# Performance work log

Measured on AMD Instinct MI355X. Metric: run time of the kernel, lower is better.

The kernel has to match this reference:

```python
"""Hybrid diffusion / flow-matching backbone: DEPTH interleaved layers over latent tokens with an un-noised context prefix.

Layer l uses token mixer (l mod 2): 0 = windowed grouped-query attention with a learned per-head sink logit,
QK-norm and 2-D axial rotary positions (latent queries see a +-128 token band plus all context keys in one softmax);
1 = short gated convolution y = W_out(B * conv3(C * v)). Every layer is followed by a gated ConvFFN
(depthwise width-3 convolution on the gate branch before SiLU). Every sub-layer is pre-RMSNorm + adaLN
(shift, scale, gate from SiLU(c) for latent tokens, SiLU(c_ctx) for context tokens, same per-layer linear map).
Context tokens pass through the same weights, read only context tokens, and carry no position.

Inputs:  x (BATCH, SEQ, D_MODEL), c (BATCH, D_MODEL), ctx (BATCH, CTX_LEN, D_MODEL), c_ctx (D_MODEL,), weights.
Output:  latent stream (BATCH, SEQ, D_MODEL).
"""
import jax, jax.numpy as jnp
from jax import lax

D_MODEL = 2048
BATCH = 1
SEQ = 8192
DEPTH = 4

GRID_W = 64
CTX_LEN = 256
N_MIXERS = 2
HEAD_DIM = 128
N_HEADS = D_MODEL // HEAD_DIM
N_KV_HEADS = N_HEADS // 4
GROUP = N_HEADS // N_KV_HEADS
D_Q = N_HEADS * HEAD_DIM
D_KV = N_KV_HEADS * HEAD_DIM
WINDOW = 128
BLOCK = 128
ROPE_PAIRS = HEAD_DIM // 4
ROPE_BASE = 10000.0
CONV_W = 3
D_FF = ((8 * D_MODEL // 3 + 255) // 256) * 256
N_ATTN_LAYERS = (DEPTH + N_MIXERS - 1) // N_MIXERS
N_CONV_LAYERS = DEPTH // N_MIXERS
EPS = 1e-6
NEG_INF = -1e30


def rms_norm(x):
    xf = x.astype(jnp.float32)
    return (xf * lax.rsqrt(jnp.mean(xf * xf, axis=-1, keepdims=True) + EPS)).astype(x.dtype)


def modulate(x, shift, scale):
    return rms_norm(x) * (1 + scale) + shift


def adaln(cond_act, w, b):
    return jnp.split(cond_act @ w + b, 6, axis=-1)


def dwconv3(x, w):
    xp = jnp.pad(x, ((0, 0), (1, 1), (0, 0)))
    return xp[:, :-2] * w[0] + xp[:, 1:-1] * w[1] + xp[:, 2:] * w[2]


def rope_tables(n):
    rows = n // GRID_W
    row = jnp.repeat(jnp.arange(rows), GRID_W).astype(jnp.float32)
    col = jnp.tile(jnp.arange(GRID_W), rows).astype(jnp.float32)
    inv = ROPE_BASE ** (-jnp.arange(ROPE_PAIRS, dtype=jnp.float32) / ROPE_PAIRS)
    ang = jnp.stack([row[:, None] * inv, col[:, None] * inv], axis=1)
    ang = jnp.broadcast_to(ang[:, :, None, :], (n, 2, 2, ROPE_PAIRS)).reshape(n, HEAD_DIM)
    return jnp.cos(ang), jnp.sin(ang)


def apply_rope(x, cos, sin):
    xf = x.astype(jnp.float32)
    xr = xf.reshape(*x.shape[:-1], 2, 2, ROPE_PAIRS)
    rot = jnp.stack([-xr[..., 1, :], xr[..., 0, :]], axis=-2).reshape(x.shape)
    return (xf * cos[:, None, :] + rot * sin[:, None, :]).astype(x.dtype)


def band_mask(n):
    nb = n // BLOCK
    qi = jnp.arange(BLOCK)[None, :, None]
    kk = jnp.arange(3 * BLOCK)[None, None, :]
    blk = jnp.arange(nb)[:, None, None]
    kpos = blk * BLOCK - BLOCK + kk
    rel = qi - kk + BLOCK
    return (jnp.abs(rel) <= WINDOW) & (kpos >= 0) & (kpos < n)


def sink_softmax(s, sink):
    m = jnp.maximum(jnp.max(s, axis=-1, keepdims=True), sink)
    e = jnp.exp(s - m)
    return e / (jnp.sum(e, axis=-1, keepdims=True) + jnp.exp(sink - m))


def project_q(h, w_q, gain):
    q = (h @ w_q).reshape(*h.shape[:-1], N_HEADS, HEAD_DIM)
    return rms_norm(q) * gain


def project_kv(h, w_kv, gain):
    k, v = jnp.split(h @ w_kv, 2, axis=-1)
    k = rms_norm(k.reshape(*h.shape[:-1], N_KV_HEADS, HEAD_DIM)) * gain
    v = v.reshape(*h.shape[:-1], N_KV_HEADS, HEAD_DIM)
    return k, v


def attention_mixer(h_x, h_c, w_qkv, w_o, q_gain, k_gain, sink, cos, sin, mask, need_ctx):
    b, n, _ = h_x.shape
    nb = n // BLOCK
    scale = HEAD_DIM ** -0.5
    w_q, w_kv = w_qkv[:, :D_Q], w_qkv[:, D_Q:]
    q = apply_rope(project_q(h_x, w_q, q_gain), cos, sin)
    k, v = project_kv(h_x, w_kv, k_gain)
    k = apply_rope(k, cos, sin)
    kc, vc = project_kv(h_c, w_kv, k_gain)
    sink_f = sink.astype(jnp.float32).reshape(N_KV_HEADS, GROUP)

    qb = q.reshape(b, nb, BLOCK, N_KV_HEADS, GROUP, HEAD_DIM)
    pad = ((0, 0), (BLOCK, BLOCK), (0, 0), (0, 0))
    kp = jnp.pad(k, pad).reshape(b, nb + 2, BLOCK, N_KV_HEADS, HEAD_DIM)
    vp = jnp.pad(v, pad).reshape(b, nb + 2, BLOCK, N_KV_HEADS, HEAD_DIM)
    kb = jnp.concatenate([kp[:, :-2], kp[:, 1:-1], kp[:, 2:]], axis=2)
    vb = jnp.concatenate([vp[:, :-2], vp[:, 1:-1], vp[:, 2:]], axis=2)
    s_loc = jnp.einsum('bnqhgd,bnkhd->bhgnqk', qb, kb).astype(jnp.float32) * scale
    s_loc = jnp.where(mask, s_loc, NEG_INF)
    s_ctx = jnp.einsum('bnqhgd,bkhd->bhgnqk', qb, kc).astype(jnp.float32) * scale
    p = sink_softmax(jnp.concatenate([s_loc, s_ctx], axis=-1),
                     sink_f[None, :, :, None, None, None]).astype(v.dtype)
    o = (jnp.einsum('bhgnqk,bnkhd->bnqhgd', p[..., :3 * BLOCK], vb)
         + jnp.einsum('bhgnqk,bkhd->bnqhgd', p[..., 3 * BLOCK:], vc))
    out_x = o.reshape(b, n, D_Q) @ w_o

    out_c = None
    if need_ctx:
        l = h_c.shape[1]
        qc = project_q(h_c, w_q, q_gain).reshape(b, l, N_KV_HEADS, GROUP, HEAD_DIM)
        s_c = jnp.einsum('bqhgd,bkhd->bhgqk', qc, kc).astype(jnp.float32) * scale
        p_c = sink_softmax(s_c, sink_f[None, :, :, None, None]).astype(vc.dtype)
        oc = jnp.einsum('bhgqk,bkhd->bqhgd', p_c, vc)
        out_c = oc.reshape(b, l, D_Q) @ w_o
    return out_x, out_c


def short_conv_mixer(h, w_in, conv_w, w_out):
    gate_b, gate_c, val = jnp.split(h @ w_in, 3, axis=-1)
    return (gate_b * dwconv3(gate_c * val, conv_w)) @ w_out


def conv_ffn(h, w_up, conv_w, conv_b, w_down):
    gate, val = jnp.split(h @ w_up, 2, axis=-1)
    gate = dwconv3(gate, conv_w) + conv_b
    return (jax.nn.silu(gate) * val) @ w_down


def setup_inputs(seed: int = 0) -> dict:
    key = jax.random.key(seed)
    ks = jax.random.split(key, 20)

    def nrm(k, shape, scale):
        return jax.random.normal(k, shape, jnp.float32) * scale

    d = D_MODEL
    return {
        "x": nrm(ks[0], (BATCH, SEQ, d), 1.0),
        "c": nrm(ks[1], (BATCH, d), 1.0),
        "ctx": nrm(ks[2], (BATCH, CTX_LEN, d), 1.0),
        "c_ctx": nrm(ks[3], (d,), 1.0),
        "w_ada": nrm(ks[4], (DEPTH, d, 6 * d), 0.5 * d ** -0.5),
        "b_ada": nrm(ks[5], (DEPTH, 6 * d), 0.02),
        "attn_w_qkv": nrm(ks[6], (N_ATTN_LAYERS, d, D_Q + 2 * D_KV), d ** -0.5),
        "attn_w_o": nrm(ks[7], (N_ATTN_LAYERS, D_Q, d), D_Q ** -0.5),
        "attn_q_gain": 1.0 + nrm(ks[8], (N_ATTN_LAYERS, HEAD_DIM), 0.1),
        "attn_k_gain": 1.0 + nrm(ks[9], (N_ATTN_LAYERS, HEAD_DIM), 0.1),
        "attn_sink": nrm(ks[10], (N_ATTN_LAYERS, N_HEADS), 0.5),
        "sc_w_in": nrm(ks[11], (N_CONV_LAYERS, d, 3 * d), d ** -0.5),
        "sc_conv": nrm(ks[12], (N_CONV_LAYERS, CONV_W, d), CONV_W ** -0.5),
        "sc_w_out": nrm(ks[13], (N_CONV_LAYERS, d, d), d ** -0.5),
        "ffn_w_up": nrm(ks[14], (DEPTH, d, 2 * D_FF), d ** -0.5),
        "ffn_conv": nrm(ks[15], (DEPTH, CONV_W, D_FF), CONV_W ** -0.5),
        "ffn_conv_b": nrm(ks[16], (DEPTH, D_FF), 0.02),
        "ffn_w_down": nrm(ks[17], (DEPTH, D_FF, d), D_FF ** -0.5),
    }


def reference(x, c, ctx, c_ctx, w_ada, b_ada, attn_w_qkv, attn_w_o, attn_q_gain, attn_k_gain,
              attn_sink, sc_w_in, sc_conv, sc_w_out, ffn_w_up, ffn_conv, ffn_conv_b, ffn_w_down):
    n = x.shape[1]
    cos, sin = rope_tables(n)
    mask = band_mask(n)
    silu_c = jax.nn.silu(c)
    silu_cc = jax.nn.silu(c_ctx)

    for l in range(DEPTH):
        is_attn = (l % N_MIXERS) == 0
        j = l // N_MIXERS
        need_ctx = l < DEPTH - 1
        sh_m, sc_m, g_m, sh_f, sc_f, g_f = [t[:, None, :] for t in adaln(silu_c, w_ada[l], b_ada[l])]
        h_x = modulate(x, sh_m, sc_m)
        y_c = None
        if need_ctx or is_attn:
            csh_m, csc_m, cg_m, csh_f, csc_f, cg_f = adaln(silu_cc, w_ada[l], b_ada[l])
            h_c = modulate(ctx, csh_m, csc_m)
        if is_attn:
            y_x, y_c = attention_mixer(h_x, h_c, attn_w_qkv[j], attn_w_o[j], attn_q_gain[j],
                                       attn_k_gain[j], attn_sink[j], cos, sin, mask, need_ctx)
        else:
            y_x = short_conv_mixer(h_x, sc_w_in[j], sc_conv[j], sc_w_out[j])
            if need_ctx:
                y_c = short_conv_mixer(h_c, sc_w_in[j], sc_conv[j], sc_w_out[j])
        x = x + g_m * y_x
        x = x + g_f * conv_ffn(modulate(x, sh_f, sc_f), ffn_w_up[l], ffn_conv[l], ffn_conv_b[l], ffn_w_down[l])
        if need_ctx:
            ctx = ctx + cg_m * y_c
            ctx = ctx + cg_f * conv_ffn(modulate(ctx, csh_f, csc_f), ffn_w_up[l], ffn_conv[l],
                                        ffn_conv_b[l], ffn_w_down[l])
    return x
```

## Files before the change

### kernel.hip

```cpp
#include <hip/hip_runtime.h>
#include <hip/hip_bf16.h>
#include <cstdio>
#include <cstdint>

__device__ __forceinline__ int hw_lane() { int l; asm volatile("v_mbcnt_lo_u32_b32 %0, -1, 0\n\tv_mbcnt_hi_u32_b32 %0, -1, %0" : "=v"(l)); return l; }

namespace pg8 {
#define PG8_LAS __attribute__((address_space(3)))
typedef unsigned short bf16_t;
typedef short bf16x8 __attribute__((ext_vector_type(8)));
typedef float f32x4 __attribute__((ext_vector_type(4)));
typedef unsigned u32x4 __attribute__((ext_vector_type(4)));
constexpr int BM = 256, BK = 64, HALF = 128, HTB = HALF * BK * 2  , STAGE_BYTES = 8 * HTB, NXCD = 8, WGM = 8;

__host__ __device__ __forceinline__ int lds_byte(int r, int c) { const int st = (r >> 4) * 2 + (c >> 5), rr = r & 15, cc = c & 31, ob = rr * 64 + cc * 2; return st * 1024 + (ob ^ (((ob >> 9) & 1) << 5)); }
__host__ __device__ __forceinline__ void stage_rc(int b, int& R, int& C) { const int st = b / 1024, sb = b % 1024, swz = sb ^ (((sb >> 9) & 1) << 5); R = (st >> 1) * 16 + swz / 64; C = (st & 1) * 32 + (swz % 64) / 2; }
__host__ __device__ __forceinline__ int perm32(int rho) { const int n = rho >> 4, i = rho & 15; return 8 * (i >> 2) + 4 * n + (i & 3); }

struct Unit { int pm, pn; };
struct Gemm { const bf16_t* A; const bf16_t* Bt; int M, N, K;
    int a_row0, a_rstride, ctx_pm, ctx_row;
    __host__ __device__ __forceinline__ size_t arow(int pm) const { return pm >= ctx_pm ? (size_t)ctx_row : (size_t)(a_row0 + pm * a_rstride); } };

struct StaticOrder {
    int nM, nN, nwg, G, c;
    __host__ __device__ void init(int M, int N, int G_, int c_) { nM = M / BM; nN = N / BM; nwg = nM * nN; G = G_; c = c_; }
    __host__ __device__ bool next(int i, Unit& u) const {
        const long L = (long)i * G + c; if (L >= nwg) return false;
        int wgid = (int)L; { const int q = nwg / NXCD, r = nwg % NXCD, xcd = wgid % NXCD, off = wgid / NXCD; wgid = (xcd < r ? xcd * (q + 1) : r * (q + 1) + (xcd - r) * q) + off; }
        const int nig = WGM * nN, gid = wgid / nig, fm = gid * WGM, gsz = (nM - fm) < WGM ? (nM - fm) : WGM;
        u.pm = fm + ((wgid % nig) % gsz); u.pn = (wgid % nig) / gsz; return true;
    }
    __device__ __forceinline__ void a_ready(const Unit&) const {}
    __device__ __forceinline__ void done(const Unit&) const {}
};

__device__ __forceinline__ unsigned cvt_pk_bf16(float lo, float hi) { unsigned r; asm volatile("v_cvt_pk_bf16_f32 %0, %1, %2" : "=v"(r) : "v"(lo), "v"(hi)); return r; }

template <int CTRL> __device__ __forceinline__ float dpp_mov(float v) { return __int_as_float(__builtin_amdgcn_mov_dpp(__float_as_int(v), CTRL, 0xF, 0xF, true)); }
__device__ __forceinline__ float fq_sum(float v) {
    v += __int_as_float(__builtin_amdgcn_ds_swizzle(__float_as_int(v), 0x401F));
    const auto rr = __builtin_amdgcn_permlane32_swap(__float_as_uint(v), __float_as_uint(v), false, false);
    return __uint_as_float(rr[0]) + __uint_as_float(rr[1]);
}
__device__ __forceinline__ float ld_acc(const float* p) { return __uint_as_float(__hip_atomic_load((const unsigned*)p, __ATOMIC_RELAXED, __HIP_MEMORY_SCOPE_AGENT)); }
__device__ __forceinline__ f32x4 ld_bias4(const float* b, int nb, int stream, int col) { const float* p = b + (size_t)stream * nb + col; const size_t q = (size_t)2 * nb;
    return (*(const f32x4*)p + *(const f32x4*)(p + q)) + (*(const f32x4*)(p + 2 * q) + *(const f32x4*)(p + 3 * q)); }
struct EpiBf16 {
    static constexpr bool PERM = true, AFTER_DRAIN = false;
    bf16_t* O; int ldc; const float* rowss; const float* bias; int nb; int pm_ctx; float inv_k, eps;
    __device__ __forceinline__ void operator()(f32x4 (&acc)[2][2][4][2], const Unit& u, int wr, int wc, int fr, int fq) const {
        const int row0 = u.pm * BM + wr * 64 + fr, col0 = u.pn * BM + wc * 32 + 8 * fq;
        const int stream = (u.pm >= pm_ctx) ? 1 : 0;
        float rs[8];
#pragma unroll
        for (int i = 0; i < 8; ++i) rs[i] = ld_acc(rowss + row0 + (i >> 2) * HALF + (i & 3) * 16);
        f32x4 bv[2][2];
#pragma unroll
        for (int bj = 0; bj < 2; ++bj)
#pragma unroll
            for (int n = 0; n < 2; ++n) bv[bj][n] = (f32x4){0.f, 0.f, 0.f, 0.f};
        { f32x4 bp[4][2][2];
#pragma unroll
          for (int q = 0; q < 4; ++q)
#pragma unroll
            for (int bj = 0; bj < 2; ++bj)
#pragma unroll
                for (int n = 0; n < 2; ++n) bp[q][bj][n] = *(const f32x4*)(bias + (size_t)(2 * q + stream) * nb + col0 + bj * HALF + 4 * n);
          asm volatile("" ::: "memory");
#pragma unroll
          for (int bj = 0; bj < 2; ++bj)
#pragma unroll
            for (int n = 0; n < 2; ++n) bv[bj][n] = (bp[0][bj][n] + bp[1][bj][n]) + (bp[2][bj][n] + bp[3][bj][n]); }
#pragma unroll
        for (int ai = 0; ai < 2; ++ai)
#pragma unroll
            for (int m = 0; m < 4; ++m) { const int row = row0 + ai * HALF + m * 16; const float r = __builtin_amdgcn_rsqf(rs[ai * 4 + m] * inv_k + eps);
                bf16_t* rowp = O + (size_t)row * ldc + col0;
#pragma unroll
                for (int bj = 0; bj < 2; ++bj) { const f32x4 v0 = acc[ai][bj][m][0] * r + bv[bj][0], v1 = acc[ai][bj][m][1] * r + bv[bj][1];
                    u32x4 w; w.x = cvt_pk_bf16(v0[0], v0[1]); w.y = cvt_pk_bf16(v0[2], v0[3]); w.z = cvt_pk_bf16(v1[0], v1[1]); w.w = cvt_pk_bf16(v1[2], v1[3]);
                    *(u32x4*)(rowp + bj * HALF) = w; } }
    }
};
struct EpiResid {
    static constexpr bool PERM = true, AFTER_DRAIN = false;
    const float* X; float* Y; int ldc; const float* gate; bf16_t* HNo; const float* scn; float* rowss; int hn_row0;
    __device__ __forceinline__ void operator()(f32x4 (&acc)[2][2][4][2], const Unit& u, int wr, int wc, int fr, int fq) const {
        const int row0 = u.pm * BM + wr * 64 + fr, col0 = u.pn * BM + wc * 32 + 8 * fq;
        f32x4 gv[2][2], sv[2][2]; float ssq[8];
#pragma unroll
        for (int bj = 0; bj < 2; ++bj)
#pragma unroll
            for (int n = 0; n < 2; ++n) { gv[bj][n] = *(const f32x4*)(gate + col0 + bj * HALF + n * 4); sv[bj][n] = *(const f32x4*)(scn + col0 + bj * HALF + n * 4) + 1.f; }
#pragma unroll
        for (int ai = 0; ai < 2; ++ai)
#pragma unroll
            for (int mp = 0; mp < 2; ++mp) {
                f32x4 xv[2][2][2];
#pragma unroll
                for (int mm = 0; mm < 2; ++mm)
#pragma unroll
                    for (int bj = 0; bj < 2; ++bj)
#pragma unroll
                        for (int n = 0; n < 2; ++n) xv[mm][bj][n] = *(const f32x4*)(X + (size_t)(row0 + ai * HALF + (2 * mp + mm) * 16) * ldc + col0 + bj * HALF + n * 4);
                asm volatile("" ::: "memory");
#pragma unroll
                for (int mm = 0; mm < 2; ++mm) { const int m = 2 * mp + mm; const int row = row0 + ai * HALF + m * 16; const size_t off = (size_t)row * ldc + col0; float ss = 0.f;
#pragma unroll
                    for (int bj = 0; bj < 2; ++bj)
#pragma unroll
                        for (int n = 0; n < 2; ++n) { const f32x4 y = xv[mm][bj][n] + gv[bj][n] * acc[ai][bj][m][n];
                            *(f32x4*)(Y + off + bj * HALF + n * 4) = y;
                            if (HNo) { ss += (y[0] * y[0] + y[1] * y[1]) + (y[2] * y[2] + y[3] * y[3]); const f32x4 a = y * sv[bj][n];
                                typedef unsigned u32x2v __attribute__((ext_vector_type(2))); u32x2v w; w.x = cvt_pk_bf16(a[0], a[1]); w.y = cvt_pk_bf16(a[2], a[3]);
                                *(u32x2v*)(HNo + (size_t)(hn_row0 + row) * ldc + col0 + bj * HALF + n * 4) = w; } }
                    ssq[ai * 4 + m] = HNo ? fq_sum(ss) : 0.f; }
                asm volatile("" ::: "memory");
            }
        if (HNo && fq == 0) {
#pragma unroll
            for (int i = 0; i < 8; ++i) unsafeAtomicAdd(rowss + row0 + (i >> 2) * HALF + (i & 3) * 16, ssq[i]);
        }
    }
};

struct EpiGlu {
    static constexpr bool PERM = true, AFTER_DRAIN = false;
    bf16_t* U; int ldu; const float* cw; const float* cb; int dff; PG8_LAS f32x4* xch; int ctx_pm, seq;
    const float* rowss; const float* bias; int nb; float inv_k, eps;
    static __device__ __forceinline__ int xi(int ci, int which, int wc, int n, int fq) { return (((ci * 2 + which) * 4 + wc) * 2 + n) * 4 + fq; }
    __device__ __forceinline__ void operator()(f32x4 (&acc)[2][2][4][2], const Unit& u, int wr, int wc, int fr_, int fq_) const {
        int t_ = hw_lane(); asm volatile("" : "+v"(t_)); const int fr = t_ & 15, fq = (t_ >> 4) & 3; (void)fr_; (void)fq_;
        const int ch0 = u.pn * 128 + wc * 32 + 8 * fq;
        const bool is_ctx = u.pm >= ctx_pm;
        { const int stream = is_ctx ? 1 : 0; f32x4 bg[2], bv[2];
#pragma unroll
            for (int n = 0; n < 2; ++n) { bg[n] = ld_bias4(bias, nb, stream, ch0 + 4 * n); bv[n] = ld_bias4(bias, nb, stream, dff + ch0 + 4 * n); }
            float rs[8];
#pragma unroll
            for (int i = 0; i < 8; ++i) { const int R = 128 * (i >> 2) + 64 * wr + 16 * (i & 3) + fr; const int trow = is_ctx ? seq + R : 254 * u.pm - 1 + R;
                rs[i] = ld_acc(rowss + (is_ctx ? trow : (trow < 0 ? 0 : (trow >= seq ? seq - 1 : trow)))); }
#pragma unroll
            for (int ai = 0; ai < 2; ++ai)
#pragma unroll
                for (int m = 0; m < 4; ++m) { const int R = 128 * ai + 64 * wr + 16 * m + fr; const int trow = is_ctx ? seq + R : 254 * u.pm - 1 + R;
                    const bool valid = is_ctx || (trow >= 0 && trow < seq);
                    const float r = valid ? __builtin_amdgcn_rsqf(rs[ai * 4 + m] * inv_k + eps) : 0.f;
#pragma unroll
                    for (int n = 0; n < 2; ++n) { const f32x4 g = acc[ai][0][m][n] * r + bg[n]; acc[ai][0][m][n] = valid ? g : (f32x4){0.f, 0.f, 0.f, 0.f}; acc[ai][1][m][n] = acc[ai][1][m][n] * r + bv[n]; } } }
#pragma unroll
        for (int ai = 0; ai < 2; ++ai) { const int ci = 2 * ai + wr;
            if (fr == 0) {
#pragma unroll
                for (int n = 0; n < 2; ++n) xch[xi(ci, 0, wc, n, fq)] = acc[ai][0][0][n]; }
            if (fr == 15) {
#pragma unroll
                for (int n = 0; n < 2; ++n) xch[xi(ci, 1, wc, n, fq)] = acc[ai][0][3][n]; } }
        asm volatile("s_waitcnt lgkmcnt(0)" ::: "memory"); __builtin_amdgcn_s_barrier(); asm volatile("" ::: "memory");
        f32x4 w0[2], w1[2], w2[2], bb[2];
#pragma unroll
        for (int n = 0; n < 2; ++n) { w0[n] = *(const f32x4*)(cw + ch0 + 4 * n); w1[n] = *(const f32x4*)(cw + dff + ch0 + 4 * n); w2[n] = *(const f32x4*)(cw + 2 * dff + ch0 + 4 * n); bb[n] = *(const f32x4*)(cb + ch0 + 4 * n); }
        const bool l15 = fr == 15, l0 = fr == 0;
#pragma unroll
        for (int ai = 0; ai < 2; ++ai) { const int ci = 2 * ai + wr;
            f32x4 up[2], dn[2];
#pragma unroll
            for (int n = 0; n < 2; ++n) { up[n] = (f32x4){0.f, 0.f, 0.f, 0.f}; dn[n] = (f32x4){0.f, 0.f, 0.f, 0.f};
                if (ci > 0) up[n] = xch[xi(ci - 1, 1, wc, n, fq)];
                if (ci < 3) dn[n] = xch[xi(ci + 1, 0, wc, n, fq)]; }
#pragma unroll
            for (int m = 0; m < 4; ++m) {
                const int R = 128 * ai + 64 * wr + 16 * m + fr;
                float o[8];
#pragma unroll
                for (int n = 0; n < 2; ++n)
#pragma unroll
                    for (int e = 0; e < 4; ++e) {
                        const float x = acc[ai][0][m][n][e];
                        const float xm1 = m > 0 ? acc[ai][0][m > 0 ? m - 1 : 0][n][e] : up[n][e];
                        const float xp1 = m < 3 ? acc[ai][0][m < 3 ? m + 1 : 3][n][e] : dn[n][e];
                        const float gu = dpp_mov<0x121>(l15 ? xm1 : x);
                        const float gd = dpp_mov<0x12F>(l0 ? xp1 : x);
                        const float t = w0[n][e] * gu + w1[n][e] * x + w2[n][e] * gd + bb[n][e];
                        o[4 * n + e] = t * __builtin_amdgcn_rcpf(1.f + __expf(-t)) * acc[ai][1][m][n][e];
                    }
                u32x4 w; w.x = cvt_pk_bf16(o[0], o[1]); w.y = cvt_pk_bf16(o[2], o[3]); w.z = cvt_pk_bf16(o[4], o[5]); w.w = cvt_pk_bf16(o[6], o[7]);
                int grow; bool ok;
                if (is_ctx) { grow = seq + R; ok = true; } else { grow = 254 * u.pm - 1 + R; ok = (R >= 1) && (R <= 254) && (grow < seq); }
                if (ok) *(u32x4*)(U + (size_t)grow * ldu + ch0) = w;
            }
        }
    }
};
template <class Epi, class Sched, bool ALIGN_EPI = false, bool SP2 = false>
__device__ __forceinline__ void gemm_phase(PG8_LAS unsigned char* lds, const Gemm g, const Sched& S, const Epi& E, const int wv  ) {
    int tid_ = (wv << 6) | hw_lane(); asm volatile("" : "+v"(tid_));
    const int tid = tid_, wid = __builtin_amdgcn_readfirstlane(tid >> 6), lane = tid & 63, wr = wid >> 2, wc = wid & 3, fr = lane & 15, fq = lane >> 4;
    const int K = g.K, nt = K / BK;
// ... 426 lines not shown
    }
    nloc = mine > 0u ? mine : 1u; nx = cnt > 0u ? cnt : 1u;
}
__device__ __forceinline__ void xcd_barrier(const XcdBarrier& b, const int wv) {
    asm volatile("s_waitcnt vmcnt(0)" ::: "memory");
    __syncthreads();
    if (wv == 0 && hw_lane() == 0) {
        unsigned long long bar_i = (unsigned long long)b.bar; asm volatile("" : "+s"(bar_i));
        unsigned* bar = (unsigned*)(GAS unsigned*)bar_i;
        __builtin_amdgcn_s_waitcnt(0);
        unsigned nloc = b.st[0], nx = b.st[1];
        if (nloc == 0u) { xcd_barrier_complete(bar, b.x, nloc, nx); b.st[0] = nloc; b.st[1] = nx; }
        const unsigned old = xb_add(&bar[XB_XSUB(b.x)], 1u);
        const unsigned gen = old / nloc;
        if (old + 1u == (gen + 1u) * nloc) {
            __builtin_amdgcn_fence(__ATOMIC_RELEASE, "agent");
            asm volatile("s_waitcnt vmcnt(0)" ::: "memory");
            const unsigned og = xb_add(&bar[XB_TOP], 1u);
            const unsigned tg = og / nx;
            if (og + 1u == (tg + 1u) * nx) xb_add(&bar[XB_TOPGEN], 1u);
            else XB_SPIN(xb_ld(&bar[XB_TOPGEN]) == tg, bar);
            __builtin_amdgcn_fence(__ATOMIC_ACQUIRE, "agent");
            xb_add(&bar[XB_XGEN(b.x)], 1u);
            asm volatile("s_waitcnt vmcnt(0)" ::: "memory");
        } else {
            XB_SPIN(xb_ld(&bar[XB_XGEN(b.x)]) == gen, bar);
            __builtin_amdgcn_fence(__ATOMIC_ACQUIRE, "agent");
            asm volatile("s_waitcnt vmcnt(0)" ::: "memory");
        }
    }
    __syncthreads();
}

struct Frame {
    LAS unsigned char* lds; char* ldsg;
    volatile LAS unsigned* MISC;
    unsigned char* ws;
    int vcu, G;
    int wv;
    float* out;
};
__device__ __forceinline__ const float* inptr(const Frame& F, int i) {
    const LAS unsigned* t = (const LAS unsigned*)(F.lds + LDSCTL_OFF + 64) + 2 * i;
    const unsigned lo = __builtin_amdgcn_readfirstlane(t[0]), hi = __builtin_amdgcn_readfirstlane(t[1]);
    return (const float*)(const GAS float*)(((unsigned long long)hi << 32) | lo);
}
#define PHASE_IDS int tid_ = (F.wv << 6) | hw_lane(); asm volatile("" : "+v"(tid_)); const int tid = tid_, lane = tid & 63, wave = __builtin_amdgcn_readfirstlane(tid >> 6); (void)lane; (void)wave
template <int CTRL> __device__ __forceinline__ float dppf(float v) { return __int_as_float(__builtin_amdgcn_mov_dpp(__float_as_int(v), CTRL, 0xF, 0xF, true)); }
#define DPP_XOR1 0xB1
#define DPP_XOR2 0x4E
#define DPP_HMIRROR 0x141
#define DPP_MIRROR 0x140
__device__ __forceinline__ float row16_sum(float v) {
    v += dppf<DPP_XOR1>(v); v += dppf<DPP_XOR2>(v); v += dppf<DPP_HMIRROR>(v); v += dppf<DPP_MIRROR>(v); return v;
}
template <int PAT> __device__ __forceinline__ float swz_xor(float v) { return __int_as_float(__builtin_amdgcn_ds_swizzle(__float_as_int(v), PAT)); }
__device__ __forceinline__ float wave_sum(float v) {
    v = row16_sum(v); v += swz_xor<0x401F>(v);
    const auto rr = __builtin_amdgcn_permlane32_swap(__float_as_uint(v), __float_as_uint(v), false, false);
    return __uint_as_float(rr[0]) + __uint_as_float(rr[1]);
}
__device__ __forceinline__ float silu_f(float x) { return x / (1.f + __expf(-x)); }

template <bool GLU_PERM, bool BIAS>
__device__ __forceinline__ float p0_transpose_item(const float* W, int K, int N, bf16* WT, LAS float* scr, int kb, int nb, int lane, const LAS float* shv = nullptr) {
    const int k0 = 64 * kb, n0 = 32 * nb;
    const int d0 = GLU_PERM ? ((n0 % DFF) / 128) * 256 + (n0 >= DFF ? 128 : 0) + (n0 % DFF) % 128 : n0;
#pragma unroll 8
    for (int i = 0; i < 32; ++i) { const int kk = 2 * i + (lane >> 5); scr[kk * 33 + (lane & 31)] = W[(size_t)(k0 + kk) * N + n0 + (lane & 31)]; }
    LDS_WAIT(); asm volatile("" ::: "memory");
    const int c = lane & 7;
#pragma unroll
    for (int j = 0; j < 4; ++j) { const int n = (lane >> 3) + 8 * j; const LAS float* s = scr + (8 * c) * 33 + n;
        v4u o; o.x = pk2(s[0 * 33], s[1 * 33]); o.y = pk2(s[2 * 33], s[3 * 33]); o.z = pk2(s[4 * 33], s[5 * 33]); o.w = pk2(s[6 * 33], s[7 * 33]);
        *(GAS v4u*)(WT + (size_t)(d0 + n) * K + k0 + 8 * c) = o; }
    float p = 0.f;
    if (BIAS) { const int sidx = lane >> 5, nn = lane & 31; const LAS float* sh = shv + sidx * DM + k0;
#pragma unroll 16
        for (int kk = 0; kk < 64; ++kk) p += sh[kk] * scr[kk * 33 + nn]; }
    LDS_WAIT(); asm volatile("" ::: "memory");
    return p;
}

template <bool BIAS_PASS>
__device__ __forceinline__ void p0_weights(Frame& F) {
    PHASE_IDS;
    const float* mod = (const float*)(F.ws + WS_MOD);
    LAS float* scr = (LAS float*)(F.lds + RING_OFF + wave * 12288 + (BIAS_PASS ? 0 : 32768));
    LAS float* shv = (LAS float*)(F.lds + RING_OFF + 8 * 12288);
    constexpr int U_QKV = (NQKV / 256) * (DM / 512), U_O = (DM / 256) * (DM / 512), U_IN = (NIN / 256) * (DM / 512), U_UP = (NUP / 256) * (DM / 512), U_DN = (DM / 256) * (DFF / 512);
    constexpr int NUNITS = BIAS_PASS ? 2 * U_QKV + 2 * U_IN + 4 * U_UP : 2 * U_O + 2 * U_O + 4 * U_DN;
    float* bg1 = (float*)(F.ws + WS_BG1); float* bup = (float*)(F.ws + WS_BUP);
    int cur_mat = -1;
    for (int un = F.vcu; un < NUNITS; un += F.G) {
        int r = un, mt, j;
        if (BIAS_PASS) {
            if (r < 2 * U_QKV) { mt = 0; j = r / U_QKV; r %= U_QKV; }
            else if ((r -= 2 * U_QKV) < 2 * U_IN) { mt = 2; j = r / U_IN; r %= U_IN; }
            else { r -= 2 * U_IN; mt = 4; j = r / U_UP; r %= U_UP; }
        } else {
            if (r < 2 * U_O) { mt = 1; j = r / U_O; r %= U_O; }
            else if ((r -= 2 * U_O) < 2 * U_O) { mt = 3; j = r / U_O; r %= U_O; }
            else { r -= 2 * U_O; mt = 5; j = r / U_DN; r %= U_DN; }
        }
        const int N = mt == 0 ? NQKV : mt == 2 ? NIN : mt == 4 ? NUP : DM;
        const int nstrip = N / 256, kq = r / nstrip, strip = r % nstrip, nb = strip * 8 + wave;
        const int want = mt == 0 ? (2 * j) * 2 : mt == 2 ? (2 * j + 1) * 2 : mt == 4 ? j * 2 + 1 : -1;
        if (BIAS_PASS && want != cur_mat) {
            __syncthreads();
            const int l = want >> 1, chunk = (want & 1) ? 3 : 0;
            for (int k = tid; k < 2 * DM; k += NWAVES * 64) shv[k] = mod[(size_t)(l * 2 + (k >= DM ? 1 : 0)) * NADA + chunk * DM + (k & (DM - 1))];
            cur_mat = want;
            __syncthreads();
        }
        float bacc = 0.f;
        for (int kbi = 0; kbi < 8; ++kbi) {
            const int kb = kq * 8 + kbi;
            if (BIAS_PASS) {
                if (mt == 0) bacc += p0_transpose_item<false, true>(inptr(F, 6) + (size_t)j * DM * NQKV, DM, NQKV, (bf16*)(F.ws + WS_WQKV + j * SZ_WQKV), scr, kb, nb, lane, shv);
                else if (mt == 2) bacc += p0_transpose_item<false, true>(inptr(F, 11) + (size_t)j * DM * NIN, DM, NIN, (bf16*)(F.ws + WS_WIN + j * SZ_WIN), scr, kb, nb, lane, shv);
                else bacc += p0_transpose_item<true, true>(inptr(F, 14) + (size_t)j * DM * NUP, DM, NUP, (bf16*)(F.ws + WS_WUP + j * SZ_WUP), scr, kb, nb, lane, shv);
            } else {
                if (mt == 1) p0_transpose_item<false, false>(inptr(F, 7) + (size_t)j * DM * DM, DM, DM, (bf16*)(F.ws + WS_WO + j * SZ_WO), scr, kb, nb, lane);
                else if (mt == 3) p0_transpose_item<false, false>(inptr(F, 13) + (size_t)j * DM * DM, DM, DM, (bf16*)(F.ws + WS_WOUT + j * SZ_WO), scr, kb, nb, lane);
                else p0_transpose_item<false, false>(inptr(F, 17) + (size_t)j * DFF * DM, DFF, DM, (bf16*)(F.ws + WS_WDN + j * SZ_WDN), scr, kb, nb, lane);
            }
        }
        if (BIAS_PASS) {
            float* bp = mt == 4 ? bup + (size_t)j * (SZ_BUP / 4) : bg1 + (size_t)(mt == 0 ? 2 * j : 2 * j + 1) * (SZ_BG1 / 4);
            bp[(size_t)(kq * 2 + (lane >> 5)) * N + nb * 32 + (lane & 31)] = bacc;
        }
    }
}

__device__ __forceinline__ void p0a_phase(Frame& F) {
    PHASE_IDS;
    {
        LAS float* sact = (LAS float*)(F.lds);
        LAS float* red = (LAS float*)(F.lds + 16384);
        const float* cv = inptr(F, 1); const float* ccv = inptr(F, 3);
        for (int k = tid; k < DM; k += NWAVES * 64) { sact[k] = silu_f(cv[k]); sact[DM + k] = silu_f(ccv[k]); }
        __syncthreads();
        float* mod = (float*)(F.ws + WS_MOD);
        const int col4 = tid % 48, rg = tid / 48;
        for (int u = F.vcu; u < DEPTH * 64; u += F.G) {
            const int l = u >> 6, c0 = (u & 63) * 192;
            if (rg < 10) {
                f32x4 a0 = {0.f, 0.f, 0.f, 0.f}, a1 = {0.f, 0.f, 0.f, 0.f};
                const float* wp = inptr(F, 4) + (size_t)l * DM * NADA + c0 + 4 * col4;
#pragma unroll 8
                for (int k = rg; k < DM; k += 10) { const f32x4 w = *(const f32x4*)(wp + (size_t)k * NADA); const float s0 = sact[k], s1 = sact[DM + k]; a0 += w * s0; a1 += w * s1; }
                *(LAS f32x4*)(red + (rg * 2 + 0) * 192 + 4 * col4) = a0; *(LAS f32x4*)(red + (rg * 2 + 1) * 192 + 4 * col4) = a1;
            }
            __syncthreads();
            if (tid < 384) { const int sI = tid / 192, jj = tid % 192; float sum = 0.f;
#pragma unroll
                for (int r = 0; r < 10; ++r) sum += red[(r * 2 + sI) * 192 + jj];
                mod[(size_t)(l * 2 + sI) * NADA + c0 + jj] = sum + inptr(F, 5)[l * NADA + c0 + jj]; }
            __syncthreads();
        }
    }
    {
        float2* rt = (float2*)(F.ws + WS_ROPE);
        for (int i = F.vcu * (NWAVES * 64) + tid; i < 192 * 32; i += F.G * NWAVES * 64) {
            const int q = i >> 5, p = i & 31, pos = q < 128 ? q : q - 128;
            const float inv = exp2f(-(float)p * (13.287712379549449f / 32.f));
            const float ang = (float)pos * inv;
            rt[i] = make_float2(__cosf(ang), __sinf(ang));
        }
    }
    if (F.vcu == 0) { v4u* z0 = (v4u*)(F.ws + WS_HN); v4u* z1 = (v4u*)(F.ws + WS_HN + (size_t)(SEQ + 1) * DM * 2); const v4u zz = {0u, 0u, 0u, 0u};
        for (int i = tid; i < DM * 2 / 16; i += NWAVES * 64) { z0[i] = zz; z1[i] = zz; } }
    p0_weights<false>(F);
}

__device__ __forceinline__ void p0b_phase(Frame& F) {
    PHASE_IDS;
    const float* mod = (const float*)(F.ws + WS_MOD);
    {
        const int gw = F.vcu * NWAVES + wave, NGW = F.G * NWAVES;
        bf16* HN = (bf16*)(F.ws + WS_HN); float* rowss = (float*)(F.ws + WS_CTL + CTL_ROWSS);
        for (int m = gw; m < MR; m += NGW) {
            const float* md = mod + (m >= SEQ ? NADA : 0) + DM;
            const f32x4* xr = (const f32x4*)(m < SEQ ? inptr(F, 0) + (size_t)m * DM : inptr(F, 2) + (size_t)(m - SEQ) * DM) + lane;
            f32x4 v[8]; float ssum = 0.f;
#pragma unroll
            for (int j = 0; j < 8; ++j) { v[j] = xr[64 * j]; ssum += (v[j].x * v[j].x + v[j].y * v[j].y) + (v[j].z * v[j].z + v[j].w * v[j].w); }
            ssum = wave_sum(ssum);
            if (lane == 0) rowss[m] = ssum;
            v2u* o8 = (v2u*)(HN + (size_t)(m < SEQ ? HN_LAT0 + m : HN_CTX0 + (m - SEQ)) * DM) + lane;
#pragma unroll
            for (int j = 0; j < 8; ++j) { const f32x4 sc = ((const f32x4*)md)[lane + 64 * j]; const f32x4 o = v[j] * (1.f + sc); v2u w; w.x = pk2(o.x, o.y); w.y = pk2(o.z, o.w); o8[64 * j] = w; }
        }
    }
    p0_weights<true>(F);
}

__device__ __forceinline__ void qkr_phase(Frame& F, int M, const float* qg, const float* kg) {
    PHASE_IDS;
    const int gw = F.vcu * NWAVES + wave, NGW = F.G * NWAVES;
    bf16* QKV = (bf16*)(F.ws + WS_QKV);
    const float2* rowtab = (const float2*)(F.ws + WS_ROPE); const float2* coltab = rowtab + 128 * 32;
    const int i = lane & 15, grp = lane >> 4;
    for (int m = gw; m < M; m += NGW) {
        const bool lat = m < SEQ;
        const int a = i >> 3, pos = a == 0 ? (m >> 6) : (m & 63);
        const float2* tab = (a == 0 ? rowtab : coltab) + pos * 32 + (i & 3) * 8;
        const bool second = (i & 4) != 0;
#pragma unroll
        for (int it = 0; it < 5; ++it) {
            const int head = it * 4 + grp;
            v4u* p = (v4u*)(QKV + (size_t)m * NQKV + head * HDIM + 8 * i);
            const v4u raw = *p;
            float x[8] = {bf_lo(raw.x), bf_hi(raw.x), bf_lo(raw.y), bf_hi(raw.y), bf_lo(raw.z), bf_hi(raw.z), bf_lo(raw.w), bf_hi(raw.w)};
            float ss = 0.f;
#pragma unroll
            for (int e = 0; e < 8; ++e) ss += x[e] * x[e];
            ss = row16_sum(ss);
            const float r = rsqrtf(ss * (1.f / HDIM) + RMS_EPS);
            const float* g = (head < NHQ ? qg : kg) + 8 * i;
#pragma unroll
            for (int e = 0; e < 8; ++e) x[e] = x[e] * r * g[e];
            if (lat) {
#pragma unroll
                for (int e = 0; e < 8; ++e) { const float part = swz_xor<0x101F>(x[e]);     const float2 cs = tab[e]; x[e] = second ? x[e] * cs.x + part * cs.y : x[e] * cs.x - part * cs.y; }
            }
            v4u w; w.x = pk2(x[0], x[1]); w.y = pk2(x[2], x[3]); w.z = pk2(x[4], x[5]); w.w = pk2(x[6], x[7]);
            *p = w;
        }
    }
}

__device__ __forceinline__ void unpack8(const v4u raw, float (&x)[8]) { x[0] = bf_lo(raw.x); x[1] = bf_hi(raw.x); x[2] = bf_lo(raw.y); x[3] = bf_hi(raw.y); x[4] = bf_lo(raw.z); x[5] = bf_hi(raw.z); x[6] = bf_lo(raw.w); x[7] = bf_hi(raw.w); }

__device__ __forceinline__ void glu_phase(Frame& F, int M, const float* cw, const float* cb) {
    PHASE_IDS;
    const int gw = F.vcu * NWAVES + wave, NGW = F.G * NWAVES;
    const bf16* GV = (const bf16*)(F.ws + WS_GV); bf16* U = (bf16*)(F.ws + WS_U);
    const int NU = (M / 16) * (DFF / 512);
    for (int u = gw; u < NU; u += NGW) {
        const int strip = u / (DFF / 512), ch = u % (DFF / 512), r0 = strip * 16, c0 = ch * 512 + lane * 8;
        float w0[8], w1[8], w2[8], bb[8];
#pragma unroll
        for (int e = 0; e < 8; ++e) { w0[e] = cw[c0 + e]; w1[e] = cw[DFF + c0 + e]; w2[e] = cw[2 * DFF + c0 + e]; bb[e] = cb[c0 + e]; }
        const bool hasp = (r0 != 0 && r0 != SEQ), hasn = (r0 + 16 != SEQ && r0 + 16 != M);
        float gp[8], gc[8], gn[8], vv[8];
        const bf16* gbase = GV + (size_t)r0 * NUP + c0;
        if (hasp) unpack8(*(const v4u*)(gbase - NUP), gp); else {
#pragma unroll
            for (int e = 0; e < 8; ++e) gp[e] = 0.f; }
        unpack8(*(const v4u*)gbase, gc);
#pragma unroll 4
        for (int r = 0; r < 16; ++r) {
            const bf16* grow = gbase + (size_t)r * NUP;
            if (r < 15 || hasn) unpack8(*(const v4u*)(grow + NUP), gn); else {
#pragma unroll
                for (int e = 0; e < 8; ++e) gn[e] = 0.f; }
            unpack8(*(const v4u*)(grow + DFF), vv);
            float o[8];
#pragma unroll
            for (int e = 0; e < 8; ++e) { const float t = w0[e] * gp[e] + w1[e] * gc[e] + w2[e] * gn[e] + bb[e]; o[e] = silu_f(t) * vv[e]; gp[e] = gc[e]; gc[e] = gn[e]; }
            v4u w; w.x = pk2(o[0], o[1]); w.y = pk2(o[2], o[3]); w.z = pk2(o[4], o[5]); w.w = pk2(o[6], o[7]);
            *(v4u*)(U + (size_t)(r0 + r) * DFF + c0) = w;
        }
    }
}

__device__ __forceinline__ void sc_phase(Frame& F, int M, const float* cw) {
    PHASE_IDS;
    const int gw = F.vcu * NWAVES + wave, NGW = F.G * NWAVES;
    const bf16* BCV = (const bf16*)(F.ws + WS_BCV); bf16* Z = (bf16*)(F.ws + WS_Z);
    const int NU = (M / 16) * (DM / 512);
    for (int u = gw; u < NU; u += NGW) {
        const int strip = u / (DM / 512), ch = u % (DM / 512), r0 = strip * 16, c0 = ch * 512 + lane * 8;
        float w0[8], w1[8], w2[8];
#pragma unroll
        for (int e = 0; e < 8; ++e) { w0[e] = cw[c0 + e]; w1[e] = cw[DM + c0 + e]; w2[e] = cw[2 * DM + c0 + e]; }
        const bool hasp = (r0 != 0 && r0 != SEQ), hasn = (r0 + 16 != SEQ && r0 + 16 != M);
        float zp[8], zc[8], zn[8], t0[8], t1[8];
        const bf16* base = BCV + (size_t)r0 * NIN + c0;
        if (hasp) { unpack8(*(const v4u*)(base - NIN + DM), t0); unpack8(*(const v4u*)(base - NIN + 2 * DM), t1);
#pragma unroll
            for (int e = 0; e < 8; ++e) zp[e] = t0[e] * t1[e]; } else {
#pragma unroll
            for (int e = 0; e < 8; ++e) zp[e] = 0.f; }
        unpack8(*(const v4u*)(base + DM), t0); unpack8(*(const v4u*)(base + 2 * DM), t1);
#pragma unroll
        for (int e = 0; e < 8; ++e) zc[e] = t0[e] * t1[e];
#pragma unroll 4
        for (int r = 0; r < 16; ++r) {
            const bf16* row = base + (size_t)r * NIN;
            if (r < 15 || hasn) { unpack8(*(const v4u*)(row + NIN + DM), t0); unpack8(*(const v4u*)(row + NIN + 2 * DM), t1);
#pragma unroll
                for (int e = 0; e < 8; ++e) zn[e] = t0[e] * t1[e]; } else {
#pragma unroll
                for (int e = 0; e < 8; ++e) zn[e] = 0.f; }
            unpack8(*(const v4u*)row, t0);
            float o[8];
#pragma unroll
            for (int e = 0; e < 8; ++e) { o[e] = t0[e] * (w0[e] * zp[e] + w1[e] * zc[e] + w2[e] * zn[e]); zp[e] = zc[e]; zc[e] = zn[e]; }
            v4u w; w.x = pk2(o[0], o[1]); w.y = pk2(o[2], o[3]); w.z = pk2(o[4], o[5]); w.w = pk2(o[6], o[7]);
            *(v4u*)(Z + (size_t)(r0 + r) * DM + c0) = w;
        }
    }
}


typedef short cg_bf16x8 __attribute__((ext_vector_type(8)));
typedef float cg_f32x16 __attribute__((ext_vector_type(16)));
template <int MODE, int KW>
__device__ __forceinline__ void ctx_gemm(Frame& F, const bf16* A, const bf16* Bt, int N, const float* Xi, float* Xo, const float* gate, bf16* HNo, const float* scn, float* rowss, bf16* Oc, int ldo, const float* bias) {
    PHASE_IDS;
    const int r32 = lane & 31, hi = lane >> 5;
    constexpr int K = KW * NWAVES, kw = KW;
    const int ncb = N / 32, nitems = (CTXL / 32) * ncb;
    LAS float* part = (LAS float*)(F.lds + RING_OFF);
    for (int it = F.vcu; it < nitems; it += F.G) {
        const int cb = it / (CTXL / 32), rb = it % (CTXL / 32);
        const bf16* ap = A + (size_t)(rb * 32 + r32) * K + wave * kw + hi * 8;
        const bf16* bp = Bt + (size_t)(cb * 32 + r32) * K + wave * kw + hi * 8;
        cg_f32x16 acc = {0.f, 0.f, 0.f, 0.f, 0.f, 0.f, 0.f, 0.f, 0.f, 0.f, 0.f, 0.f, 0.f, 0.f, 0.f, 0.f};
        constexpr int CH = (KW == 256) ? 16 : 22;
        static_assert(KW % (16 * CH) == 0, "ctx_gemm: chunking");
#pragma unroll 1
        for (int k = 0; k < KW; k += 16 * CH) {
            cg_bf16x8 a[CH], b[CH];
#pragma unroll
            for (int q = 0; q < CH; ++q) { a[q] = *(const cg_bf16x8*)(ap + k + 16 * q); b[q] = *(const cg_bf16x8*)(bp + k + 16 * q); }
            __builtin_amdgcn_sched_barrier(0);
#pragma unroll
            for (int q = 0; q < CH; ++q) acc = __builtin_amdgcn_mfma_f32_32x32x16_bf16(a[q], b[q], acc, 0, 0, 0);
            __builtin_amdgcn_sched_barrier(0);
        }
#pragma unroll
        for (int r = 0; r < 16; ++r) part[(wave * 16 + r) * 64 + lane] = acc[r];
        __syncthreads();
        float oldv[2] = {0.f, 0.f};
#pragma unroll
        for (int h = 0; h < 2; ++h) {
            const int e = tid + h * (NWAVES * 64), r = e >> 6, ln = e & 63;
            float sum = 0.f;
#pragma unroll
            for (int w = 0; w < NWAVES; ++w) sum += part[(w * 16 + r) * 64 + ln];
            const int row = rb * 32 + (r & 3) + 8 * (r >> 2) + 4 * (ln >> 5), col = cb * 32 + (ln & 31);
            if (MODE == 0) {
                const float y = Xi[(size_t)row * DM + col] + gate[col] * sum; Xo[(size_t)row * DM + col] = y;
                if (HNo) { HNo[(size_t)row * DM + col] = (bf16)(pk2(y * (1.f + scn[col]), 0.f) & 0xffffu);
                    float ss = row16_sum(y * y); ss += swz_xor<0x401F>(ss);
                    if ((ln & 31) == 0) oldv[h] = unsafeAtomicAdd(rowss + row, ss); }
            } else { const float rinv = __builtin_amdgcn_rsqf(pg8::ld_acc(rowss + row) * (1.f / DM) + RMS_EPS); const float bsum = (bias[(size_t)1 * N + col] + bias[(size_t)3 * N + col]) + (bias[(size_t)5 * N + col] + bias[(size_t)7 * N + col]);
                Oc[(size_t)row * ldo + col] = (bf16)(pk2(rinv * sum + bsum, 0.f) & 0xffffu); }
        }
        if (MODE == 0) asm volatile("" :: "v"(oldv[0]), "v"(oldv[1]));
        __syncthreads();
    }
}

__device__ __forceinline__ att::BlockRef<att::bf16, att::bf16> att_ref(int L, const att::bf16* QKV, att::bf16* AO, const float* sink) {
    att::BlockRef<att::bf16, att::bf16> r; int hq, row0;
    if (L < 512) { const int qb = L >> 4; hq = L & 15; row0 = qb * 256; r.jlo = qb == 0 ? 0 : 4 * qb - 2; const int jhi = (4 * qb + 6 > SEQ / 64) ? SEQ / 64 : 4 * qb + 6; r.ntb = jhi - r.jlo; }
    else { hq = L - 512; row0 = SEQ; r.jlo = 0; r.ntb = 0; }
    r.P0 = row0;
    r.Q = QKV + (size_t)row0 * NQKV + hq * HDIM; r.K = QKV + DM + (hq >> 2) * HDIM; r.V = QKV + DM + NHKV * HDIM + (hq >> 2) * HDIM; r.O = AO + (size_t)row0 * DM + hq * HDIM;
    r.m0 = sink[hq] * 11.313708498984761f;
    return r;
}
__device__ __forceinline__ void attn_phase(Frame& F, const float* sink, bool with_ctx) {
    const att::bf16* QKV = (const att::bf16*)(F.ws + WS_QKV); att::bf16* AO = (att::bf16*)(F.ws + WS_AO);
    const int NU = 512 + (with_ctx ? 16 : 0);
    int L = F.vcu; if (L >= NU) return;
    att::BlockRef<att::bf16, att::bf16> cur = att_ref(L, QKV, AO, sink);
    att::Seam<att::bf16> S;
    att::causal_swa_prime<att::bf16, att::bf16>(cur, F.ldsg + RING_OFF, S, F.wv);
    for (;;) {
        const bool more = L + F.G < NU; const int Ln = more ? L + F.G : L;
        const att::BlockRef<att::bf16, att::bf16> nxt = more ? att_ref(Ln, QKV, AO, sink) : cur;
        att::causal_swa_block<att::bf16, att::bf16>(cur, nxt, F.ldsg + RING_OFF, S, F.wv);
        if (!more) break;
        cur = nxt; L = Ln;
    }
}

#ifndef DUP_P0
#define DUP_P0 1
#endif
#ifndef DUP_N1
#define DUP_N1 1
#endif
#ifndef DUP_G1
// ... 143 lines not shown
```

Measured before the change: 3.764 ms.

## Merge weight-prep passes, batch loads in QK-rope and shortconv, unpermute residual epilogue

```diff
diff --git a/kernel.hip b/kernel.hip
--- a/kernel.hip
+++ b/kernel.hip
@@ -84,15 +84,15 @@
     }
 };
 struct EpiResid {
-    static constexpr bool PERM = true, AFTER_DRAIN = false;
+    static constexpr bool PERM = false, AFTER_DRAIN = false;
     const float* X; float* Y; int ldc; const float* gate; bf16_t* HNo; const float* scn; float* rowss; int hn_row0;
     __device__ __forceinline__ void operator()(f32x4 (&acc)[2][2][4][2], const Unit& u, int wr, int wc, int fr, int fq) const {
-        const int row0 = u.pm * BM + wr * 64 + fr, col0 = u.pn * BM + wc * 32 + 8 * fq;
+        const int row0 = u.pm * BM + wr * 64 + fr, col0 = u.pn * BM + wc * 32 + 4 * fq;
         f32x4 gv[2][2], sv[2][2]; float ssq[8];
 #pragma unroll
         for (int bj = 0; bj < 2; ++bj)
 #pragma unroll
-            for (int n = 0; n < 2; ++n) { gv[bj][n] = *(const f32x4*)(gate + col0 + bj * HALF + n * 4); sv[bj][n] = *(const f32x4*)(scn + col0 + bj * HALF + n * 4) + 1.f; }
+            for (int n = 0; n < 2; ++n) { gv[bj][n] = *(const f32x4*)(gate + col0 + bj * HALF + n * 16); sv[bj][n] = *(const f32x4*)(scn + col0 + bj * HALF + n * 16) + 1.f; }
 #pragma unroll
         for (int ai = 0; ai < 2; ++ai)
 #pragma unroll
@@ -103,7 +103,7 @@
 #pragma unroll
                     for (int bj = 0; bj < 2; ++bj)
 #pragma unroll
-                        for (int n = 0; n < 2; ++n) xv[mm][bj][n] = *(const f32x4*)(X + (size_t)(row0 + ai * HALF + (2 * mp + mm) * 16) * ldc + col0 + bj * HALF + n * 4);
+                        for (int n = 0; n < 2; ++n) xv[mm][bj][n] = *(const f32x4*)(X + (size_t)(row0 + ai * HALF + (2 * mp + mm) * 16) * ldc + col0 + bj * HALF + n * 16);
                 asm volatile("" ::: "memory");
 #pragma unroll
                 for (int mm = 0; mm < 2; ++mm) { const int m = 2 * mp + mm; const int row = row0 + ai * HALF + m * 16; const size_t off = (size_t)row * ldc + col0; float ss = 0.f;
@@ -111,10 +111,10 @@
                     for (int bj = 0; bj < 2; ++bj)
 #pragma unroll
                         for (int n = 0; n < 2; ++n) { const f32x4 y = xv[mm][bj][n] + gv[bj][n] * acc[ai][bj][m][n];
-                            *(f32x4*)(Y + off + bj * HALF + n * 4) = y;
+                            *(f32x4*)(Y + off + bj * HALF + n * 16) = y;
                             if (HNo) { ss += (y[0] * y[0] + y[1] * y[1]) + (y[2] * y[2] + y[3] * y[3]); const f32x4 a = y * sv[bj][n];
                                 typedef unsigned u32x2v __attribute__((ext_vector_type(2))); u32x2v w; w.x = cvt_pk_bf16(a[0], a[1]); w.y = cvt_pk_bf16(a[2], a[3]);
-                                *(u32x2v*)(HNo + (size_t)(hn_row0 + row) * ldc + col0 + bj * HALF + n * 4) = w; } }
+                                *(u32x2v*)(HNo + (size_t)(hn_row0 + row) * ldc + col0 + bj * HALF + n * 16) = w; } }
                     ssq[ai * 4 + m] = HNo ? fq_sum(ss) : 0.f; }
                 asm volatile("" ::: "memory");
             }
@@ -707,57 +707,6 @@
     return p;
 }
 
-template <bool BIAS_PASS>
-__device__ __forceinline__ void p0_weights(Frame& F) {
-    PHASE_IDS;
-    const float* mod = (const float*)(F.ws + WS_MOD);
-    LAS float* scr = (LAS float*)(F.lds + RING_OFF + wave * 12288 + (BIAS_PASS ? 0 : 32768));
-    LAS float* shv = (LAS float*)(F.lds + RING_OFF + 8 * 12288);
-    constexpr int U_QKV = (NQKV / 256) * (DM / 512), U_O = (DM / 256) * (DM / 512), U_IN = (NIN / 256) * (DM / 512), U_UP = (NUP / 256) * (DM / 512), U_DN = (DM / 256) * (DFF / 512);
-    constexpr int NUNITS = BIAS_PASS ? 2 * U_QKV + 2 * U_IN + 4 * U_UP : 2 * U_O + 2 * U_O + 4 * U_DN;
-    float* bg1 = (float*)(F.ws + WS_BG1); float* bup = (float*)(F.ws + WS_BUP);
-    int cur_mat = -1;
-    for (int un = F.vcu; un < NUNITS; un += F.G) {
-        int r = un, mt, j;
-        if (BIAS_PASS) {
-            if (r < 2 * U_QKV) { mt = 0; j = r / U_QKV; r %= U_QKV; }
-            else if ((r -= 2 * U_QKV) < 2 * U_IN) { mt = 2; j = r / U_IN; r %= U_IN; }
-            else { r -= 2 * U_IN; mt = 4; j = r / U_UP; r %= U_UP; }
-        } else {
-            if (r < 2 * U_O) { mt = 1; j = r / U_O; r %= U_O; }
-            else if ((r -= 2 * U_O) < 2 * U_O) { mt = 3; j = r / U_O; r %= U_O; }
-            else { r -= 2 * U_O; mt = 5; j = r / U_DN; r %= U_DN; }
-        }
-        const int N = mt == 0 ? NQKV : mt == 2 ? NIN : mt == 4 ? NUP : DM;
-        const int nstrip = N / 256, kq = r / nstrip, strip = r % nstrip, nb = strip * 8 + wave;
-        const int want = mt == 0 ? (2 * j) * 2 : mt == 2 ? (2 * j + 1) * 2 : mt == 4 ? j * 2 + 1 : -1;
-        if (BIAS_PASS && want != cur_mat) {
-            __syncthreads();
-            const int l = want >> 1, chunk = (want & 1) ? 3 : 0;
-            for (int k = tid; k < 2 * DM; k += NWAVES * 64) shv[k] = mod[(size_t)(l * 2 + (k >= DM ? 1 : 0)) * NADA + chunk * DM + (k & (DM - 1))];
-            cur_mat = want;
-            __syncthreads();
-        }
-        float bacc = 0.f;
-        for (int kbi = 0; kbi < 8; ++kbi) {
-            const int kb = kq * 8 + kbi;
-            if (BIAS_PASS) {
-                if (mt == 0) bacc += p0_transpose_item<false, true>(inptr(F, 6) + (size_t)j * DM * NQKV, DM, NQKV, (bf16*)(F.ws + WS_WQKV + j * SZ_WQKV), scr, kb, nb, lane, shv);
-                else if (mt == 2) bacc += p0_transpose_item<false, true>(inptr(F, 11) + (size_t)j * DM * NIN, DM, NIN, (bf16*)(F.ws + WS_WIN + j * SZ_WIN), scr, kb, nb, lane, shv);
-                else bacc += p0_transpose_item<true, true>(inptr(F, 14) + (size_t)j * DM * NUP, DM, NUP, (bf16*)(F.ws + WS_WUP + j * SZ_WUP), scr, kb, nb, lane, shv);
-            } else {
-                if (mt == 1) p0_transpose_item<false, false>(inptr(F, 7) + (size_t)j * DM * DM, DM, DM, (bf16*)(F.ws + WS_WO + j * SZ_WO), scr, kb, nb, lane);
-                else if (mt == 3) p0_transpose_item<false, false>(inptr(F, 13) + (size_t)j * DM * DM, DM, DM, (bf16*)(F.ws + WS_WOUT + j * SZ_WO), scr, kb, nb, lane);
-                else p0_transpose_item<false, false>(inptr(F, 17) + (size_t)j * DFF * DM, DFF, DM, (bf16*)(F.ws + WS_WDN + j * SZ_WDN), scr, kb, nb, lane);
-            }
-        }
-        if (BIAS_PASS) {
-            float* bp = mt == 4 ? bup + (size_t)j * (SZ_BUP / 4) : bg1 + (size_t)(mt == 0 ? 2 * j : 2 * j + 1) * (SZ_BG1 / 4);
-            bp[(size_t)(kq * 2 + (lane >> 5)) * N + nb * 32 + (lane & 31)] = bacc;
-        }
-    }
-}
-
 __device__ __forceinline__ void p0a_phase(Frame& F) {
     PHASE_IDS;
     {
@@ -796,7 +745,6 @@
     }
     if (F.vcu == 0) { v4u* z0 = (v4u*)(F.ws + WS_HN); v4u* z1 = (v4u*)(F.ws + WS_HN + (size_t)(SEQ + 1) * DM * 2); const v4u zz = {0u, 0u, 0u, 0u};
         for (int i = tid; i < DM * 2 / 16; i += NWAVES * 64) { z0[i] = zz; z1[i] = zz; } }
-    p0_weights<false>(F);
 }
 
 __device__ __forceinline__ void p0b_phase(Frame& F) {
@@ -818,7 +766,47 @@
             for (int j = 0; j < 8; ++j) { const f32x4 sc = ((const f32x4*)md)[lane + 64 * j]; const f32x4 o = v[j] * (1.f + sc); v2u w; w.x = pk2(o.x, o.y); w.y = pk2(o.z, o.w); o8[64 * j] = w; }
         }
     }
-    p0_weights<true>(F);
+    {
+        LAS float* scr = (LAS float*)(F.lds + RING_OFF + wave * 12288);
+        LAS float* shv = (LAS float*)(F.lds + RING_OFF + 8 * 12288);
+        constexpr int U_QKV = (NQKV / 256) * (DM / 512), U_O = (DM / 256) * (DM / 512), U_IN = (NIN / 256) * (DM / 512), U_UP = (NUP / 256) * (DM / 512), U_DN = (DM / 256) * (DFF / 512);
+        constexpr int NUNITS = 2 * (U_QKV + U_O + U_IN + U_O) + 4 * (U_UP + U_DN);
+        float* bg1 = (float*)(F.ws + WS_BG1); float* bup = (float*)(F.ws + WS_BUP);
+        int cur_mat = -1;
+        for (int un = F.vcu; un < NUNITS; un += F.G) {
+            int r = un, mt, j;
+            if (r < 2 * U_QKV) { mt = 0; j = r / U_QKV; r %= U_QKV; }
+            else if ((r -= 2 * U_QKV) < 2 * U_O) { mt = 1; j = r / U_O; r %= U_O; }
+            else if ((r -= 2 * U_O) < 2 * U_IN) { mt = 2; j = r / U_IN; r %= U_IN; }
+            else if ((r -= 2 * U_IN) < 2 * U_O) { mt = 3; j = r / U_O; r %= U_O; }
+            else if ((r -= 2 * U_O) < 4 * U_UP) { mt = 4; j = r / U_UP; r %= U_UP; }
+            else { r -= 4 * U_UP; mt = 5; j = r / U_DN; r %= U_DN; }
+            const int N = mt == 0 ? NQKV : mt == 2 ? NIN : mt == 4 ? NUP : DM, K = mt == 5 ? DFF : DM;
+            const int nstrip = N / 256, kq = r / nstrip, strip = r % nstrip, nb = strip * 8 + wave;
+            const int want = mt == 0 ? (2 * j) * 2 : mt == 2 ? (2 * j + 1) * 2 : mt == 4 ? j * 2 + 1 : -1;
+            if (want >= 0 && want != cur_mat) {
+                __syncthreads();
+                const int l = want >> 1, chunk = (want & 1) ? 3 : 0;
+                for (int k = tid; k < 2 * DM; k += NWAVES * 64) shv[k] = mod[(size_t)(l * 2 + (k >= DM ? 1 : 0)) * NADA + chunk * DM + (k & (DM - 1))];
+                cur_mat = want;
+                __syncthreads();
+            }
+            float bacc = 0.f;
+            for (int kbi = 0; kbi < 8; ++kbi) {
+                const int kb = kq * 8 + kbi;
+                if (mt == 0) bacc += p0_transpose_item<false, true>(inptr(F, 6) + (size_t)j * DM * NQKV, DM, NQKV, (bf16*)(F.ws + WS_WQKV + j * SZ_WQKV), scr, kb, nb, lane, shv);
+                else if (mt == 1) p0_transpose_item<false, false>(inptr(F, 7) + (size_t)j * DM * DM, DM, DM, (bf16*)(F.ws + WS_WO + j * SZ_WO), scr, kb, nb, lane);
+                else if (mt == 2) bacc += p0_transpose_item<false, true>(inptr(F, 11) + (size_t)j * DM * NIN, DM, NIN, (bf16*)(F.ws + WS_WIN + j * SZ_WIN), scr, kb, nb, lane, shv);
+                else if (mt == 3) p0_transpose_item<false, false>(inptr(F, 13) + (size_t)j * DM * DM, DM, DM, (bf16*)(F.ws + WS_WOUT + j * SZ_WO), scr, kb, nb, lane);
+                else if (mt == 4) bacc += p0_transpose_item<true, true>(inptr(F, 14) + (size_t)j * DM * NUP, DM, NUP, (bf16*)(F.ws + WS_WUP + j * SZ_WUP), scr, kb, nb, lane, shv);
+                else p0_transpose_item<false, false>(inptr(F, 17) + (size_t)j * DFF * DM, DFF, DM, (bf16*)(F.ws + WS_WDN + j * SZ_WDN), scr, kb, nb, lane);
+            }
+            if (want >= 0) {
+                float* bp = mt == 4 ? bup + (size_t)j * (SZ_BUP / 4) : bg1 + (size_t)(mt == 0 ? 2 * j : 2 * j + 1) * (SZ_BG1 / 4);
+                bp[(size_t)(kq * 2 + (lane >> 5)) * N + nb * 32 + (lane & 31)] = bacc;
+            }
+        }
+    }
 }
 
 __device__ __forceinline__ void qkr_phase(Frame& F, int M, const float* qg, const float* kg) {
@@ -832,11 +820,15 @@
         const int a = i >> 3, pos = a == 0 ? (m >> 6) : (m & 63);
         const float2* tab = (a == 0 ? rowtab : coltab) + pos * 32 + (i & 3) * 8;
         const bool second = (i & 4) != 0;
+        v4u raws[5];
+#pragma unroll
+        for (int it = 0; it < 5; ++it) raws[it] = *(const v4u*)(QKV + (size_t)m * NQKV + (it * 4 + grp) * HDIM + 8 * i);
+        asm volatile("" ::: "memory");
 #pragma unroll
         for (int it = 0; it < 5; ++it) {
             const int head = it * 4 + grp;
             v4u* p = (v4u*)(QKV + (size_t)m * NQKV + head * HDIM + 8 * i);
-            const v4u raw = *p;
+            const v4u raw = raws[it];
             float x[8] = {bf_lo(raw.x), bf_hi(raw.x), bf_lo(raw.y), bf_hi(raw.y), bf_lo(raw.z), bf_hi(raw.z), bf_lo(raw.w), bf_hi(raw.w)};
             float ss = 0.f;
 #pragma unroll
@@ -912,24 +904,27 @@
         unpack8(*(const v4u*)(base + DM), t0); unpack8(*(const v4u*)(base + 2 * DM), t1);
 #pragma unroll
         for (int e = 0; e < 8; ++e) zc[e] = t0[e] * t1[e];
-#pragma unroll 4
-        for (int r = 0; r < 16; ++r) {
-            const bf16* row = base + (size_t)r * NIN;
-            if (r < 15 || hasn) { unpack8(*(const v4u*)(row + NIN + DM), t0); unpack8(*(const v4u*)(row + NIN + 2 * DM), t1);
-#pragma unroll
-                for (int e = 0; e < 8; ++e) zn[e] = t0[e] * t1[e]; } else {
-#pragma unroll
-                for (int e = 0; e < 8; ++e) zn[e] = 0.f; }
-            unpack8(*(const v4u*)row, t0);
-            float o[8];
-#pragma unroll
-            for (int e = 0; e < 8; ++e) { o[e] = t0[e] * (w0[e] * zp[e] + w1[e] * zc[e] + w2[e] * zn[e]); zp[e] = zc[e]; zc[e] = zn[e]; }
-            v4u w; w.x = pk2(o[0], o[1]); w.y = pk2(o[2], o[3]); w.z = pk2(o[4], o[5]); w.w = pk2(o[6], o[7]);
-            *(v4u*)(Z + (size_t)(r0 + r) * DM + c0) = w;
-        }
-    }
-}
-
+        for (int rb = 0; rb < 16; rb += 4) {
+            v4u rc[4], rv[4], rbv[4];
+#pragma unroll
+            for (int q = 0; q < 4; ++q) { const bf16* row = base + (size_t)(rb + q) * NIN; rc[q] = *(const v4u*)(row + NIN + DM); rv[q] = *(const v4u*)(row + NIN + 2 * DM); rbv[q] = *(const v4u*)row; }
+            asm volatile("" ::: "memory");
+#pragma unroll
+            for (int q = 0; q < 4; ++q) { const int r = rb + q;
+                unpack8(rc[q], t0); unpack8(rv[q], t1);
+                const bool has = (r < 15) || hasn;
+#pragma unroll
+                for (int e = 0; e < 8; ++e) zn[e] = has ? t0[e] * t1[e] : 0.f;
+                unpack8(rbv[q], t0);
+                float o[8];
+#pragma unroll
+                for (int e = 0; e < 8; ++e) { o[e] = t0[e] * (w0[e] * zp[e] + w1[e] * zc[e] + w2[e] * zn[e]); zp[e] = zc[e]; zc[e] = zn[e]; }
+                v4u w; w.x = pk2(o[0], o[1]); w.y = pk2(o[2], o[3]); w.z = pk2(o[4], o[5]); w.w = pk2(o[6], o[7]);
+                *(v4u*)(Z + (size_t)(r0 + r) * DM + c0) = w;
+            }
+        }
+    }
+}
 
 typedef short cg_bf16x8 __attribute__((ext_vector_type(8)));
 typedef float cg_f32x16 __attribute__((ext_vector_type(16)));
```

New measurement: 3.734 ms. Within noise of the previous version (-0.8%).
